# Performance work log

Hardware: AMD Instinct MI355X
Metric: run time of the kernel (lower is better)

Reference implementation:

```python
"""One inference step (DEPTH layers) of a hybrid decoder trunk serving a prompt group and a sample group with the same weights.

Trunk: even layers = parallel head groups of a multi-scale causal pooling mixer (A) and a chunked causal spatial-gating MLP (B) behind one combined input projection and one output projection; odd layers = short gated convolution mixer (C). Every mixer branch carries its own SiLU gate path (Mamba-style widening, no separate channel mixer). Every layer then cross-attends (4 heads) into 256 memory tokens. Pre-RMSNorm, plain residual adds, final RMSNorm. No positional encoding (all mixers are position-aware by construction).

Inputs:
  x_prompt    (BATCH, SEQ, D_MODEL)          prompt tokens, positions 0..SEQ-1
  x_sample    (DEC_BATCH, DEC_SEQ, D_MODEL)  new tokens at positions PAST_LEN..PAST_LEN+DEC_SEQ-1
  mem_prompt  (BATCH, N_MEM, D_MODEL)        memory tokens of the prompt group
  state_pool  (N_EVEN, DEC_BATCH, POOL_CTX, W_A)   last 15 pooling-input rows per even layer
  state_conv  (N_ODD, DEC_BATCH, CONV_CTX, W_C)    last 2 convolution-input rows per odd layer
  cache_mem_k (DEPTH, DEC_BATCH, N_MEM, XA_HEADS, XA_HD)  memory keys per layer
  cache_mem_v (DEPTH, DEC_BATCH, N_MEM, XA_HEADS, XA_HD)  memory values per layer
  followed by the weights.
N_EVEN = (DEPTH + 1) // 2, N_ODD = DEPTH // 2.

Output tuple:
  y_prompt          (BATCH, SEQ, D_MODEL)
  y_sample          (DEC_BATCH, DEC_SEQ, D_MODEL)
  new_pool_prompt   (N_EVEN, BATCH, POOL_CTX, W_A)
  new_pool_sample   (N_EVEN, DEC_BATCH, POOL_CTX, W_A)
  new_conv_prompt   (N_ODD, BATCH, CONV_CTX, W_C)
  new_conv_sample   (N_ODD, DEC_BATCH, CONV_CTX, W_C)
  new_sgu_v_sample  (N_EVEN, DEC_BATCH, DEC_SEQ, W_B)   normalised v rows opening the new 128-chunk
  new_mem_k_prompt  (DEPTH, BATCH, N_MEM, XA_HEADS, XA_HD)
  new_mem_v_prompt  (DEPTH, BATCH, N_MEM, XA_HEADS, XA_HD)
"""
import jax, jax.numpy as jnp
from jax import lax

D_MODEL = 1024
BATCH = 8
SEQ = 2048
DEPTH = 4
DEC_BATCH = 128
DEC_SEQ = 1
PAST_LEN = 16384

W_A = D_MODEL
W_B = D_MODEL
W_C = 2 * D_MODEL
POOL_WINDOWS = (2, 4, 8, 16)
POOL_GROUPS = 4
POOL_GW = W_A // POOL_GROUPS
POOL_CTX = 15
SGU_GROUPS = 4
SGU_GW = W_B // SGU_GROUPS
CHUNK = 128
CONV_WIDTH = 3
CONV_CTX = CONV_WIDTH - 1
N_MEM = 256
XA_HEADS = 4
XA_HD = D_MODEL // XA_HEADS
EPS = 1e-6


def rms_norm(x, g):
    xf = x.astype(jnp.float32)
    y = xf * lax.rsqrt(jnp.mean(xf * xf, axis=-1, keepdims=True) + EPS)
    return (y * g.astype(jnp.float32)).astype(x.dtype)


def causal_multi_pool(ext, n_new, pos0):
    """ext: (b, POOL_CTX + n_new, W_A), context rows then new rows.
    Returns trailing-window mean minus the token for the n_new rows, per channel group."""
    n_ctx = ext.shape[1] - n_new
    cs = jnp.cumsum(ext.astype(jnp.float32), axis=1)
    cs = jnp.pad(cs, ((0, 0), (1, 0), (0, 0)))
    pos = pos0 + jnp.arange(n_new)
    outs = []
    for g, w in enumerate(POOL_WINDOWS):
        sl = slice(g * POOL_GW, (g + 1) * POOL_GW)
        hi = cs[:, n_ctx + 1:n_ctx + 1 + n_new, sl]
        lo = cs[:, n_ctx + 1 - w:n_ctx + 1 - w + n_new, sl]
        cnt = jnp.minimum(pos + 1, w).astype(jnp.float32)[None, :, None]
        outs.append((hi - lo) / cnt)
    mean = jnp.concatenate(outs, axis=-1)
    return (mean - ext[:, n_ctx:].astype(jnp.float32)).astype(ext.dtype)


def chunk_spatial_mix(v, w_s, b_s):
    """v: (b, L, W_B); sequence starts on a chunk boundary. Causal per-chunk position mixing per head group."""
    b, L, _ = v.shape
    n_chunks = -(-L // CHUNK)
    lp = n_chunks * CHUNK
    vp = jnp.pad(v, ((0, 0), (0, lp - L), (0, 0))).reshape(b, n_chunks, CHUNK, SGU_GROUPS, SGU_GW)
    mask = jnp.tril(jnp.ones((CHUNK, CHUNK), dtype=bool))
    w = jnp.where(mask[None], w_s, jnp.zeros_like(w_s))
    mixed = jnp.einsum('gts,bnsgc->bntgc', w, vp) + b_s.T[None, None, :, :, None]
    return mixed.reshape(b, lp, W_B)[:, :L]


def pool_sgu_mixer(h, pool_buf, pos0, w_in, pool_maps, pool_scale, sgu_w, sgu_b, sgu_g, w_out):
    """h: (b, L, D). Returns mixer output, new pooling buffer, normalised v rows."""
    b, L, _ = h.shape
    z = h @ w_in
    xa = z[..., :W_A]
    ga = z[..., W_A:2 * W_A]
    u = z[..., 2 * W_A:2 * W_A + W_B]
    v = z[..., 2 * W_A + W_B:2 * W_A + 2 * W_B]
    gb = z[..., 2 * W_A + 2 * W_B:]
    ext = jnp.concatenate([pool_buf, xa], axis=1)
    pooled = causal_multi_pool(ext, L, pos0).reshape(b, L, POOL_GROUPS, POOL_GW)
    ya = jnp.einsum('blgc,gcd->blgd', pooled, pool_maps).reshape(b, L, W_A) * pool_scale
    ya = ya * jax.nn.silu(ga)
    vn = rms_norm(v, sgu_g)
    yb = u * chunk_spatial_mix(vn, sgu_w, sgu_b) * jax.nn.silu(gb)
    out = jnp.concatenate([ya, yb], axis=-1) @ w_out
    return out, ext[:, -POOL_CTX:], vn


def short_conv_mixer(h, conv_buf, w_in, conv_w, w_out):
    """h: (b, L, D). y = W_out(B * conv3(C * x) * silu(g))."""
    L = h.shape[1]
    z = h @ w_in
    bg = z[..., :W_C]
    cg = z[..., W_C:2 * W_C]
    xc = z[..., 2 * W_C:3 * W_C]
    g = z[..., 3 * W_C:]
    ext = jnp.concatenate([conv_buf, cg * xc], axis=1)
    y = conv_w[0] * ext[:, 0:L] + conv_w[1] * ext[:, 1:L + 1] + conv_w[2] * ext[:, 2:L + 2]
    out = (bg * y * jax.nn.silu(g)) @ w_out
    return out, ext[:, -CONV_CTX:]


def memory_kv(mem, g, w_k, w_v):
    b, m, _ = mem.shape
    mn = rms_norm(mem, g)
    k = (mn @ w_k).reshape(b, m, XA_HEADS, XA_HD)
    v = (mn @ w_v).reshape(b, m, XA_HEADS, XA_HD)
    return k, v


def cross_attend(h, k, v, w_q, w_o):
    b, L, _ = h.shape
    q = (h @ w_q).reshape(b, L, XA_HEADS, XA_HD)
    s = jnp.einsum('blhd,bmhd->bhlm', q, k).astype(jnp.float32) * (XA_HD ** -0.5)
    p = jax.nn.softmax(s, axis=-1).astype(v.dtype)
    o = jnp.einsum('bhlm,bmhd->blhd', p, v).reshape(b, L, D_MODEL)
    return o @ w_o


def setup_inputs(seed: int = 0) -> dict:
    key = jax.random.key(seed)
    ks = jax.random.split(key, 26)
    n_even = (DEPTH + 1) // 2
    n_odd = DEPTH // 2

    def nrm(k, shape, scale=1.0):
        return jax.random.normal(k, shape, jnp.float32) * scale

    return {
        "x_prompt": nrm(ks[0], (BATCH, SEQ, D_MODEL)),
        "x_sample": nrm(ks[1], (DEC_BATCH, DEC_SEQ, D_MODEL)),
        "mem_prompt": nrm(ks[2], (BATCH, N_MEM, D_MODEL)),
        "state_pool": nrm(ks[3], (n_even, DEC_BATCH, POOL_CTX, W_A)),
        "state_conv": nrm(ks[4], (n_odd, DEC_BATCH, CONV_CTX, W_C)),
        "cache_mem_k": nrm(ks[5], (DEPTH, DEC_BATCH, N_MEM, XA_HEADS, XA_HD)),
        "cache_mem_v": nrm(ks[6], (DEPTH, DEC_BATCH, N_MEM, XA_HEADS, XA_HD)),
        "norm_mix_g": 1.0 + nrm(ks[7], (DEPTH, D_MODEL), 0.05),
        "norm_xattn_g": 1.0 + nrm(ks[8], (DEPTH, D_MODEL), 0.05),
        "norm_mem_g": 1.0 + nrm(ks[9], (DEPTH, D_MODEL), 0.05),
        "w_in_ab": nrm(ks[10], (n_even, D_MODEL, 2 * W_A + 3 * W_B), D_MODEL ** -0.5),
        "pool_maps": nrm(ks[11], (n_even, POOL_GROUPS, POOL_GW, POOL_GW), POOL_GW ** -0.5),
        "pool_scale": 0.5 + nrm(ks[12], (n_even, W_A), 0.05),
        "sgu_w": nrm(ks[13], (n_even, SGU_GROUPS, CHUNK, CHUNK), CHUNK ** -0.5),
        "sgu_b": 1.0 + nrm(ks[14], (n_even, SGU_GROUPS, CHUNK), 0.1),
        "sgu_g": 1.0 + nrm(ks[15], (n_even, W_B), 0.05),
        "w_out_ab": nrm(ks[16], (n_even, W_A + W_B, D_MODEL), (W_A + W_B) ** -0.5),
        "w_in_c": nrm(ks[17], (n_odd, D_MODEL, 4 * W_C), D_MODEL ** -0.5),
        "conv_w": nrm(ks[18], (n_odd, CONV_WIDTH, W_C), CONV_WIDTH ** -0.5),
        "w_out_c": nrm(ks[19], (n_odd, W_C, D_MODEL), W_C ** -0.5),
        "w_q": nrm(ks[20], (DEPTH, D_MODEL, D_MODEL), D_MODEL ** -0.5),
        "w_k": nrm(ks[21], (DEPTH, D_MODEL, D_MODEL), D_MODEL ** -0.5),
        "w_v": nrm(ks[22], (DEPTH, D_MODEL, D_MODEL), D_MODEL ** -0.5),
        "w_o": nrm(ks[23], (DEPTH, D_MODEL, D_MODEL), D_MODEL ** -0.5),
        "norm_final_g": 1.0 + nrm(ks[24], (D_MODEL,), 0.05),
    }


def reference(x_prompt, x_sample, mem_prompt, state_pool, state_conv, cache_mem_k, cache_mem_v,
              norm_mix_g, norm_xattn_g, norm_mem_g, w_in_ab, pool_maps, pool_scale, sgu_w, sgu_b,
              sgu_g, w_out_ab, w_in_c, conv_w, w_out_c, w_q, w_k, w_v, w_o, norm_final_g):
    bp = x_prompt.shape[0]
    xp, xs = x_prompt, x_sample
    pool_p, pool_s, conv_p, conv_s, vrows_s, mem_k_p, mem_v_p = [], [], [], [], [], [], []
    for i in range(DEPTH):
        j = i // 2
        hp = rms_norm(xp, norm_mix_g[i])
        hs = rms_norm(xs, norm_mix_g[i])
        if i % 2 == 0:
            prm = (w_in_ab[j], pool_maps[j], pool_scale[j], sgu_w[j], sgu_b[j], sgu_g[j], w_out_ab[j])
            zero_buf = jnp.zeros((bp, POOL_CTX, W_A), xp.dtype)
            op, buf_p, _ = pool_sgu_mixer(hp, zero_buf, 0, *prm)
            os_, buf_s, v_s = pool_sgu_mixer(hs, state_pool[j], PAST_LEN, *prm)
            pool_p.append(buf_p)
            pool_s.append(buf_s)
            vrows_s.append(v_s)
        else:
            zero_buf = jnp.zeros((bp, CONV_CTX, W_C), xp.dtype)
            op, buf_p = short_conv_mixer(hp, zero_buf, w_in_c[j], conv_w[j], w_out_c[j])
            os_, buf_s = short_conv_mixer(hs, state_conv[j], w_in_c[j], conv_w[j], w_out_c[j])
            conv_p.append(buf_p)
            conv_s.append(buf_s)
        xp = xp + op
        xs = xs + os_
        kp, vp = memory_kv(mem_prompt, norm_mem_g[i], w_k[i], w_v[i])
        mem_k_p.append(kp)
        mem_v_p.append(vp)
        xp = xp + cross_attend(rms_norm(xp, norm_xattn_g[i]), kp, vp, w_q[i], w_o[i])
        xs = xs + cross_attend(rms_norm(xs, norm_xattn_g[i]), cache_mem_k[i], cache_mem_v[i], w_q[i], w_o[i])
    y_prompt = rms_norm(xp, norm_final_g)
    y_sample = rms_norm(xs, norm_final_g)
    return (y_prompt, y_sample, jnp.stack(pool_p), jnp.stack(pool_s), jnp.stack(conv_p), jnp.stack(conv_s),
            jnp.stack(vrows_s), jnp.stack(mem_k_p), jnp.stack(mem_v_p))
```

## Files before the change

kernel.hip:

```cpp
#include <hip/hip_runtime.h>
#include <cstdio>
#include <cstdint>
#ifndef REP_MASK
#define REP_MASK 0
#endif
__device__ __forceinline__ int hw_lane() { int l; asm volatile("v_mbcnt_lo_u32_b32 %0, -1, 0\n\tv_mbcnt_hi_u32_b32 %0, -1, %0" : "=v"(l)); return l; }
namespace pg8 {
#define PG8_LAS __attribute__((address_space(3)))
typedef unsigned short bf16_t;
typedef short bf16x8 __attribute__((ext_vector_type(8)));
typedef float f32x4 __attribute__((ext_vector_type(4)));
typedef unsigned u32x4 __attribute__((ext_vector_type(4)));
constexpr int BM = 256, BK = 64, HALF = 128, HTB = HALF * BK * 2  , STAGE_BYTES = 8 * HTB, NXCD = 8, WGM = 8;

__host__ __device__ __forceinline__ int lds_byte(int r, int c) { const int st = (r >> 4) * 2 + (c >> 5), rr = r & 15, cc = c & 31, ob = rr * 64 + cc * 2; return st * 1024 + (ob ^ (((ob >> 9) & 1) << 5)); }
__host__ __device__ __forceinline__ void stage_rc(int b, int& R, int& C) { const int st = b / 1024, sb = b % 1024, swz = sb ^ (((sb >> 9) & 1) << 5); R = (st >> 1) * 16 + swz / 64; C = (st & 1) * 32 + (swz % 64) / 2; }
__host__ __device__ __forceinline__ int perm32(int rho) { const int n = rho >> 4, i = rho & 15; return 8 * (i >> 2) + 4 * n + (i & 3); }

struct Unit { int pm, pn; };
struct Gemm { const bf16_t* A; const bf16_t* Bt; int M, N, K; };

struct StaticOrder {
    int nM, nN, nwg, G, c;
    __host__ __device__ __forceinline__ void init(int M, int N, int G_, int c_) { nM = M / BM; nN = N / BM; nwg = nM * nN; G = G_; c = c_; }
// ... 142 lines not shown
constexpr int D = 1024, MP = 16384, MS = 128, SEQ = 2048, NBATCH = 8, NMEM = 256, MMEM = 2048, DEPTH = 4;
constexpr int NAB = 5120, NC = 8192;
constexpr float EPS = 1e-6f;
constexpr float QSCALE = 0.0625f * 1.4426950408889634f;

constexpr size_t O_Y = 0, O_YS = O_Y + (size_t)MP * D, O_POOLP = O_YS + (size_t)MS * D, O_POOLS = O_POOLP + 2 * 8 * 15 * 1024,
                 O_CONVP = O_POOLS + (size_t)2 * 128 * 15 * 1024, O_CONVS = O_CONVP + 2 * 8 * 2 * 2048, O_SGUV = O_CONVS + (size_t)2 * 128 * 2 * 2048,
                 O_MEMK = O_SGUV + 2 * 128 * 1024, O_MEMV = O_MEMK + (size_t)4 * MMEM * D, O_END = O_MEMV + (size_t)4 * MMEM * D;
static_assert(O_END == 39239680, "output size");

constexpr size_t MiB = 1u << 20;
constexpr size_t WS_CTL = 0, CTL_ZERO_BYTES = 1 * MiB;
constexpr size_t WS_AB1 = 2 * MiB, WS_C1 = 22 * MiB, WS_AB2 = 54 * MiB, WS_C2 = 62 * MiB, WS_WQ = 70 * MiB, WS_WKV = 78 * MiB, WS_WO = 94 * MiB, WS_PMT = 102 * MiB;
constexpr size_t WS_XB = 104 * MiB;
constexpr size_t WS_RSQ = 137 * MiB, WS_VSQ = 138 * MiB;
constexpr size_t WS_SMALL = 139 * MiB;
constexpr size_t WS_Z = 140 * MiB;
constexpr size_t WS_A2 = 268 * MiB;
constexpr size_t WS_Q = 332 * MiB, WS_O = 364 * MiB;
constexpr size_t WS_MEMB = 396 * MiB, WS_KB = 400 * MiB, WS_VB = 416 * MiB;
constexpr size_t WS_XS = 432 * MiB, WS_SZ = 433 * MiB, WS_SA2 = 437 * MiB, WS_SQ = 438 * MiB, WS_SO = 439 * MiB, WS_SIDE = 440 * MiB  , WS_END = 444 * MiB;
constexpr int CW_BAR = 4096, CW_RANK = 8192;

constexpr int RING_BYTES = 131072, LDSCTL_OFF = RING_BYTES, MISC_OFF = LDSCTL_OFF + 320, HALO_OFF = RING_BYTES + 1024  , RSTD_OFF = HALO_OFF + 8192  , LDS_BYTES = 147456;

#define LDS_WAIT() asm volatile("s_waitcnt lgkmcnt(0)" ::: "memory")
#define LDS_BARRIER() asm volatile("s_waitcnt lgkmcnt(0)\n\ts_barrier" ::: "memory")

#define XB_TMO      128
#define XB_XCNT(j)  (256  + 64 * (j))
#define XB_XSUB(j)  (1280 + 64 * (j))
#define XB_XGEN(j)  (2304 + 64 * (j))
#define XB_TOP      3328
#define XB_TOPGEN   3392
#define XCD_BAR_WORDS 3456
#define XB_SPIN_CAP (1u << 18)

__device__ __forceinline__ unsigned xb_ld(unsigned* p)              { return __hip_atomic_load(p, __ATOMIC_RELAXED, __HIP_MEMORY_SCOPE_AGENT); }
__device__ __forceinline__ unsigned xb_add(unsigned* p, unsigned v) { return __hip_atomic_fetch_add(p, v, __ATOMIC_RELAXED, __HIP_MEMORY_SCOPE_AGENT); }
__device__ __forceinline__ unsigned xb_xcc_id() { return (unsigned)__builtin_amdgcn_s_getreg((3 << 11) | 20) & 0xFu; }
#define XB_SPIN(cond, bar) do { unsigned _sp = 0; while (cond) { __builtin_amdgcn_s_sleep(1); \
    if ((++_sp & 255u) == 0u) { if (xb_ld(&(bar)[XB_TMO])) break; if (_sp > XB_SPIN_CAP) { atomicAdd(&(bar)[XB_TMO], 1u); break; } } } } while (0)

struct XcdBarrier {
    int wave;
    unsigned* bar; unsigned x;
    volatile LAS unsigned* st;
// ... 135 lines not shown
                        f32x4 v0 = acc[ai][bj][m][0] * rs, v1 = acc[ai][bj][m][1] * rs;
                        if (kind == 1) { v0 = silu4(v0); v1 = silu4(v1); }
                        if (kind == 2) ss += dot4(v0, v0) + dot4(v1, v1);
                        *(u32x4*)(dst + bj * 128) = pack8(v0, v1);
                        if (kind == 0 && (row & 2047) >= 2033) {
                            float* po = pool_out + ((size_t)(row >> 11) * 15 + ((row & 2047) - 2033)) * 1024 + (tile & 3) * 256 + bj * 128 + cw;
                            *(f32x4*)po = v0; *(f32x4*)(po + 4) = v1;
                        }
                    }
                    if (kind == 2) { ss += shx(ss, 16, 16 * fq + fr); ss += shx(ss, 32, 16 * fq + fr); if (fq == 0) vsq[(size_t)row * 16 + (tile - 8) * 4 + wc] = ss; }
                } else {
                    const int cb = tile - 12;
                    bf16_t* dst = Z + (size_t)3 * MP * D + (size_t)row * D + cb * 128 + cw;
                    const f32x4 u0 = acc[ai][0][m][0] * rs, u1 = acc[ai][0][m][1] * rs, g0 = acc[ai][1][m][0] * rs, g1 = acc[ai][1][m][1] * rs;
                    *(u32x4*)dst = pack8(u0 * silu4(g0), u1 * silu4(g1));
                }
            }
    }
};
__device__ __forceinline__ float dpp_shr1(float old, float v) { return __builtin_bit_cast(float, __builtin_amdgcn_update_dpp(__builtin_bit_cast(int, old), __builtin_bit_cast(int, v), 0x111, 0xf, 0xf, false)); }
__device__ __forceinline__ float dpp_shr2(float old, float v) { return __builtin_bit_cast(float, __builtin_amdgcn_update_dpp(__builtin_bit_cast(int, old), __builtin_bit_cast(int, v), 0x112, 0xf, 0xf, false)); }
struct EpiG1Odd {
    static constexpr bool PERM = true, AFTER_DRAIN = false, REP_EPI = false;
    const float* rsq; bf16_t* A2; const float* cw; float* conv_out; float* side; LAS float* halo; LAS const float* rtab; int pm0;
    __device__ __forceinline__ void operator()(const f32x4 (&acc)[2][2][4][2], const Unit& u, int wr, int wc, int fr_, int fq_) const {
        int fr = fr_, fq = fq_; asm volatile("" : "+v"(fr), "+v"(fq));
        const int chl = wc * 16 + 4 * fq, ch = u.pn * 64 + chl;
        const f32x4 w0 = *(const f32x4*)(cw + ch), w1 = *(const f32x4*)(cw + 2048 + ch), w2 = *(const f32x4*)(cw + 4096 + ch);
        f32x4 e[2][4]; float rsv[2][4];
#pragma unroll
        for (int ai = 0; ai < 2; ++ai)
#pragma unroll
            for (int m = 0; m < 4; ++m) {
                const int rb = 8 * ai + 4 * wr + m, row = u.pm * 256 + 16 * rb + fr;
                const float rs = u.pm == pm0 ? rtab[16 * rb + fr] : rstd16(rsq + (size_t)row * 16); rsv[ai][m] = rs;
                e[ai][m] = (acc[ai][0][m][0] * rs) * (acc[ai][0][m][1] * rs);
                if (fr >= 14) *(LAS f32x4*)(halo + (rb * 2 + (fr - 14)) * 64 + chl) = e[ai][m];
                if (m & 1) asm volatile("" ::: "memory");
            }
        asm volatile("s_waitcnt lgkmcnt(0)" ::: "memory"); __builtin_amdgcn_s_barrier(); asm volatile("" ::: "memory");
        float* sd = side + (size_t)u.pm * 6 * 2048 + ch;
#pragma unroll
        for (int ai = 0; ai < 2; ++ai)
#pragma unroll
            for (int m = 0; m < 4; ++m) {
                const int rb = 8 * ai + 4 * wr + m, row = u.pm * 256 + 16 * rb + fr;
                const float rs = rsv[ai][m];
                const f32x4 sg = (acc[ai][1][m][0] * rs) * silu4(acc[ai][1][m][1] * rs);
                f32x4 h0 = (f32x4){0.f, 0.f, 0.f, 0.f}, h1 = h0;
                if (rb > 0) { h0 = *(const LAS f32x4*)(halo + ((rb - 1) * 2 + 0) * 64 + chl); h1 = *(const LAS f32x4*)(halo + ((rb - 1) * 2 + 1) * 64 + chl); }
                const f32x4 hx = fr == 0 ? h0 : h1, ev = e[ai][m];
// ... 7 lines not shown
                if (rb == 15 && fr >= 14) {
                    *(f32x4*)(sd + (2 + fr - 14) * 2048) = ev;
                    if ((u.pm & 7) == 7) *(f32x4*)(conv_out + ((size_t)(u.pm >> 3) * 2 + (fr - 14)) * 2048 + ch) = ev;
                }
            }
    }
};
__device__ __forceinline__ void conv_fixup(const float* side, const float* cw, bf16_t* A2, int pm, int tid) {
    if ((pm & 7) == 0) return;
    const int ch = 4 * tid;
    const float* sp = side + (size_t)(pm - 1) * 6 * 2048 + ch; const float* sc = side + (size_t)pm * 6 * 2048 + ch;
    const f32x4 em2 = *(const f32x4*)(sp + 2 * 2048), em1 = *(const f32x4*)(sp + 3 * 2048), e0 = *(const f32x4*)sc, e1 = *(const f32x4*)(sc + 2048), s0 = *(const f32x4*)(sc + 4 * 2048), s1 = *(const f32x4*)(sc + 5 * 2048);
    const f32x4 w0 = *(const f32x4*)(cw + ch), w1 = *(const f32x4*)(cw + 2048 + ch), w2 = *(const f32x4*)(cw + 4096 + ch);
    *(u32x2*)(A2 + (size_t)(pm * 256) * 2048 + ch) = pack4(s0 * (w0 * em2 + w1 * em1 + w2 * e0));
    *(u32x2*)(A2 + (size_t)(pm * 256 + 1) * 2048 + ch) = pack4(s1 * (w0 * em1 + w1 * e0 + w2 * e1));
}
struct EpiRes {
    static constexpr bool PERM = true, AFTER_DRAIN = false, REP_EPI = false;
    bf16_t* xb; float* rsq;
    __device__ __forceinline__ void operator()(const f32x4 (&acc)[2][2][4][2], const Unit& u, int wr, int wc, int fr_, int fq_) const {
        int fr = fr_, fq = fq_; asm volatile("" : "+v"(fr), "+v"(fq));
        const int cw = wc * 32 + 8 * fq;
#pragma unroll
        for (int ai = 0; ai < 2; ++ai)
#pragma unroll
            for (int m = 0; m < 4; ++m) {
                const int row = u.pm * 256 + ai * 128 + wr * 64 + m * 16 + fr;
                float ss = 0.f;
#pragma unroll
                for (int bj = 0; bj < 2; ++bj) {
                    bf16_t* p = xb + (size_t)row * D + u.pn * 256 + bj * 128 + cw;
                    f32x4 b0, b1; unpack8(*(const u32x4*)p, b0, b1);
                    const u32x4 wv = pack8(b0 + acc[ai][bj][m][0], b1 + acc[ai][bj][m][1]);
                    *(u32x4*)p = wv;
                    f32x4 r0, r1; unpack8(wv, r0, r1);
                    ss += dot4(r0, r0) + dot4(r1, r1);
                }
                ss += shx(ss, 16, 16 * fq + fr); ss += shx(ss, 32, 16 * fq + fr);
                if (fq == 0) rsq[(size_t)row * 16 + u.pn * 4 + wc] = ss;
            }
    }
};
struct EpiProbe {
    static constexpr bool PERM = true, AFTER_DRAIN = false, REP_EPI = false;
    bf16_t* O; int ldc;
    __device__ __forceinline__ void operator()(const f32x4 (&acc)[2][2][4][2], const Unit& u, int wr, int wc, int fr_, int fq_) const {
        int fr = fr_, fq = fq_; asm volatile("" : "+v"(fr), "+v"(fq));
        const int cw = wc * 32 + 8 * fq;
#pragma unroll
        for (int ai = 0; ai < 2; ++ai)
#pragma unroll
            for (int m = 0; m < 4; ++m) {
                const int row = u.pm * 256 + ai * 128 + wr * 64 + m * 16 + fr;
#pragma unroll
                for (int bj = 0; bj < 2; ++bj) *(u32x4*)(O + (size_t)row * ldc + u.pn * 256 + bj * 128 + cw) = pack8(acc[ai][bj][m][0], acc[ai][bj][m][1]);
            }
    }
};
struct EpiQ {
    static constexpr bool PERM = true, AFTER_DRAIN = false, REP_EPI = false;
    const float* rsq; bf16_t* Q; LAS const float* rtab; int pm0;
    __device__ __forceinline__ void operator()(const f32x4 (&acc)[2][2][4][2], const Unit& u, int wr, int wc, int fr_, int fq_) const {
        int fr = fr_, fq = fq_; asm volatile("" : "+v"(fr), "+v"(fq));
// ... 15 lines not shown
    __device__ __forceinline__ void operator()(const f32x4 (&acc)[2][2][4][2], const Unit& u, int wr, int wc, int fr_, int fq_) const {
        int fr = fr_, fq = fq_; asm volatile("" : "+v"(fr), "+v"(fq));
        const int layer = u.pn >> 3, isv = (u.pn >> 2) & 1, cw = (u.pn & 3) * 256 + wc * 32 + 8 * fq;
        float* of = (isv ? outv : outk) + (size_t)layer * MMEM * D; bf16_t* ob = (isv ? vb : kb) + (size_t)layer * MMEM * D;
#pragma unroll
        for (int ai = 0; ai < 2; ++ai)
#pragma unroll
            for (int m = 0; m < 4; ++m) {
                const int row = u.pm * 256 + ai * 128 + wr * 64 + m * 16 + fr;
                const float rs = rstdm[row];
#pragma unroll
                for (int bj = 0; bj < 2; ++bj) {
                    const size_t off = (size_t)row * D + bj * 128 + cw;
                    const f32x4 v0 = acc[ai][bj][m][0] * rs, v1 = acc[ai][bj][m][1] * rs;
                    *(f32x4*)(of + off) = v0; *(f32x4*)(of + off + 4) = v1;
                    *(u32x4*)(ob + off) = pack8(v0, v1);
                }
            }
    }
};

__device__ __forceinline__ void p0_tr_item(const float* W, int ldw, int k0, int srccol, const float* gk, float sc, bf16_t* WT, int K, int dstn0, LAS float* scr, int lane) {
    float v[32];
    const float* wp = W + (size_t)(k0 + (lane >> 5)) * ldw + srccol;
#pragma unroll
    for (int i = 0; i < 32; ++i) v[i] = wp[(size_t)(2 * i) * ldw];
#pragma unroll
    for (int i = 0; i < 32; ++i) scr[(2 * i + (lane >> 5)) * 33 + (lane & 31)] = v[i];
    LDS_WAIT(); asm volatile("" ::: "memory");
    const int c = lane & 7;
    f32x4 g0 = (f32x4){sc, sc, sc, sc}, g1 = g0;
    if (gk) { g0 = *(const f32x4*)(gk + k0 + 8 * c) * sc; g1 = *(const f32x4*)(gk + k0 + 8 * c + 4) * sc; }
#pragma unroll
    for (int jj = 0; jj < 4; ++jj) {
        const int n = (lane >> 3) + 8 * jj; const LAS float* s = scr + (8 * c) * 33 + n;
        u32x4 o; o.x = cvt_pk_bf16(s[0 * 33] * g0[0], s[1 * 33] * g0[1]); o.y = cvt_pk_bf16(s[2 * 33] * g0[2], s[3 * 33] * g0[3]); o.z = cvt_pk_bf16(s[4 * 33] * g1[0], s[5 * 33] * g1[1]); o.w = cvt_pk_bf16(s[6 * 33] * g1[2], s[7 * 33] * g1[3]);
        *(u32x4*)(WT + (size_t)(dstn0 + n) * K + k0 + 8 * c) = o;
    }
    LDS_WAIT(); asm volatile("" ::: "memory");
}
__device__ __forceinline__ void p0_tr_matrix(const float* W, int ldw, int K, int Nd, const float* gk, float sc, bf16_t* WT, int perm, int r, LAS float* scr, int lane) {
    const int nblk = Nd / 32, kb = r / nblk, nb = r % nblk, dstn0 = 32 * nb, dn = dstn0 + (lane & 31);
    const int srccol = perm == 0 ? dn : (perm == 1 ? src_even(dn) : src_odd(dn));
    p0_tr_item(W, ldw, 64 * kb, srccol, gk, sc, WT, K, dstn0, scr, lane);
}
__device__ __forceinline__ float p0_row(const float* src, bf16_t* dst, float* copy, int lane) {
    const f32x4* xr = (const f32x4*)src + lane;
    f32x4 v[4]; float s = 0.f;
#pragma unroll
    for (int jj = 0; jj < 4; ++jj) { v[jj] = xr[64 * jj]; s += dot4(v[jj], v[jj]); }
    s = wave_sum(s, lane);
    u32x2* o8 = (u32x2*)dst + lane;
#pragma unroll
    for (int jj = 0; jj < 4; ++jj) o8[64 * jj] = pack4(v[jj]);
    if (copy) {
// ... 247 lines not shown
                    }
            }
            if (c < 7) ATT_LSTORE((c + 1) & 1);
            __syncthreads();
        }
#pragma unroll
        for (int dt = 0; dt < 16; ++dt) *(u32x2*)(((bf16_t*)(F.ws + WS_O)) + rowq * D + h * 256 + 16 * dt + 4 * fq) = pack4(Oa[dt] * inv);
#undef ATT_GLOAD
#undef ATT_LSTORE
    }
}

template <class Epi>
__device__ __forceinline__ void skinny_gemm(Frame& F0, const bf16_t* A, const bf16_t* Bt, int N, int K, const Epi& E) {
    Frame F = launder(F0);
    LAS unsigned char* lds = F.lds;
    const int tid = F.tid, lane = F.lane, w = F.wave, fr = lane & 15, fq = lane >> 4;
    const int nstrips = N / 32, kslice = K / 8, nks = kslice / 32;
    for (int strip = F.bx; strip < nstrips; strip += F.G) {
        f32x4 acc[8][2];
#pragma unroll
        for (int mt = 0; mt < 8; ++mt) { acc[mt][0] = (f32x4){0.f, 0.f, 0.f, 0.f}; acc[mt][1] = (f32x4){0.f, 0.f, 0.f, 0.f}; }
        const bf16_t* ap = A + (size_t)fr * K + w * kslice + 8 * fq; const bf16_t* bp = Bt + (size_t)(strip * 32 + fr) * K + w * kslice + 8 * fq;
#pragma unroll 2
        for (int ks = 0; ks < nks; ++ks) {
            const bf16x8 B0 = *(const bf16x8*)(bp + 32 * ks), B1 = *(const bf16x8*)(bp + (size_t)16 * K + 32 * ks);
#pragma unroll
            for (int mt = 0; mt < 8; ++mt) {
                const bf16x8 Af = *(const bf16x8*)(ap + (size_t)(16 * mt) * K + 32 * ks);
                acc[mt][0] = MFMA16(B0, Af, acc[mt][0]); acc[mt][1] = MFMA16(B1, Af, acc[mt][1]);
            }
        }
#pragma unroll
        for (int mt = 0; mt < 8; ++mt)
#pragma unroll
            for (int nt = 0; nt < 2; ++nt) *(LAS f32x4*)(lds + ((size_t)((w * 128 + 16 * mt + fr) * 32 + 16 * nt + 4 * fq)) * 4) = acc[mt][nt];
        __syncthreads();
        const int row = tid >> 2, cq = tid & 3;
        f32x4 s0 = (f32x4){0.f, 0.f, 0.f, 0.f}, s1 = s0;
#pragma unroll
        for (int ww = 0; ww < 8; ++ww) { const LAS f32x4* p = (const LAS f32x4*)(lds + ((size_t)((ww * 128 + row) * 32 + 8 * cq)) * 4); s0 += p[0]; s1 += p[1]; }
        E(row, strip, strip * 32 + 8 * cq, s0, s1);
        __syncthreads();
    }
}
struct SEpiZ {
    const float* rsqs; float* SZ; int ldz, mode;
    __device__ __forceinline__ void operator()(int row, int strip, int col, f32x4 s0, f32x4 s1) const {
        const float rs = rstd32(rsqs + row * 32); const int oc0 = mode == 0 ? src_even(col) : src_odd(col), oc1 = mode == 0 ? src_even(col + 4) : src_odd(col + 4);
        float* p = SZ + (size_t)row * ldz; *(f32x4*)(p + oc0) = s0 * rs; *(f32x4*)(p + oc1) = s1 * rs;
    }
};
struct SEpiRes {
    float* xs; bf16_t* xb; float* rsqs;
// ... 18 lines not shown
    const float* z = ((float*)(F.ws + WS_SZ)) + (size_t)b * 8192;
    float vv[2], ss = 0.f;
#pragma unroll
    for (int k = 0; k < 2; ++k) { vv[k] = z[3072 + tid + 512 * k]; ss += vv[k] * vv[k]; }
    ss = wave_sum(ss, lane); if (lane == 0) red[w] = ss;
#pragma unroll
    for (int k = 0; k < 2; ++k) {
        const int c = tid + 512 * k, g = c >> 8, win = 2 << g; const float xa = z[c];
        const float* st = FIN(3) + ((size_t)(j * 128 + b) * 15) * 1024 + c;
        float s = xa; for (int r = 16 - win; r < 15; ++r) s += st[(size_t)r * 1024];
        pl[c] = s / (float)win - xa;
        float* po = F.out + O_POOLS + ((size_t)(j * 128 + b) * 15) * 1024 + c;
        for (int r = 0; r < 14; ++r) po[(size_t)r * 1024] = st[(size_t)(r + 1) * 1024];
        po[(size_t)14 * 1024] = xa;
    }
    __syncthreads();
    float tot = 0.f;
#pragma unroll
    for (int i = 0; i < 8; ++i) tot += red[i];
    const float rv = rsqrtf(tot * (1.0f / D) + EPS);
#pragma unroll
    for (int k = 0; k < 2; ++k) {
        const int d = tid + 512 * k, g = d >> 8, dd = d & 255;
        const float* pm = FIN(11) + (size_t)(j * 4 + g) * 65536 + dd; const LAS float* pg = pl + g * 256;
        float a = 0.f;
#pragma unroll 8
        for (int c = 0; c < 256; ++c) a += pg[c] * pm[(size_t)c * 256];
        const float ya = a * FIN(12)[j * 1024 + d] * silu_f(z[1024 + d]);
        const float vn = vv[k] * rv * FIN(15)[j * 1024 + d];
        F.out[O_SGUV + (size_t)(j * 128 + b) * 1024 + d] = vn;
        const float mixed = FIN(13)[(size_t)(j * 4 + g) * 16384] * vn + FIN(14)[(j * 4 + g) * 128];
        const float yb = z[2048 + d] * mixed * silu_f(z[4096 + d]);
        ((bf16_t*)(F.ws + WS_SA2))[(size_t)b * 2048 + d] = (bf16_t)(cvt_pk_bf16(ya, 0.f) & 0xffffu); ((bf16_t*)(F.ws + WS_SA2))[(size_t)b * 2048 + 1024 + d] = (bf16_t)(cvt_pk_bf16(yb, 0.f) & 0xffffu);
    }
    __syncthreads();
}
__device__ __forceinline__ void sample_conv_odd(Frame& F0, int j, int b) {
    Frame F = launder(F0);
    const int tid = F.tid;
    const float* z = ((float*)(F.ws + WS_SZ)) + (size_t)b * 8192;
    const float* cw = FIN(18) + (size_t)j * 3 * 2048;
#pragma unroll
    for (int k = 0; k < 4; ++k) {
        const int c = tid + 512 * k;
        const float e = z[2048 + c] * z[4096 + c];
        const float s0 = FIN(4)[((size_t)(j * 128 + b) * 2 + 0) * 2048 + c], s1 = FIN(4)[((size_t)(j * 128 + b) * 2 + 1) * 2048 + c];
        const float y = cw[c] * s0 + cw[2048 + c] * s1 + cw[4096 + c] * e;
        ((bf16_t*)(F.ws + WS_SA2))[(size_t)b * 2048 + c] = (bf16_t)(cvt_pk_bf16(z[c] * y * silu_f(z[6144 + c]), 0.f) & 0xffffu);
        float* po = F.out + O_CONVS + ((size_t)(j * 128 + b) * 2) * 2048 + c; po[0] = s1; po[2048] = e;
    }
// ... 170 lines not shown
        }
#pragma unroll
        for (int dt = 0; dt < 16; ++dt) *(u32x2*)(((bf16_t*)(F.ws + WS_O)) + rowq * D + h * 256 + 16 * dt + 4 * fq) = pack4(Oa[dt] * inv);
#undef ATT_GLOAD
#undef ATT_LSTORE
    }
#undef FA_SLOAD
    *(LAS f32x4*)(red + w * 512 + 4 * lane) = a0; *(LAS f32x4*)(red + w * 512 + 256 + 4 * lane) = a1;
    __syncthreads();
    {
        float o = 0.f;
#pragma unroll
        for (int ww = 0; ww < 8; ++ww) o += red[ww * 512 + tid];
        ((bf16_t*)(F.ws + WS_SO))[(size_t)sb * D + hp * 512 + tid] = (bf16_t)(cvt_pk_bf16(o, 0.f) & 0xffffu);
    }
    __syncthreads();
}
__device__ __forceinline__ void final_norm(Frame& F0) {
    Frame F = launder(F0);
    const int gw = F.bx * NWAVES + F.wave, NGW = F.G * NWAVES, lane = F.lane;
    f32x4 g[4];
#pragma unroll
    for (int jj = 0; jj < 4; ++jj) g[jj] = ((const f32x4*)FIN(24) + lane)[64 * jj];
    for (int m = gw; m < MP + MS; m += NGW) {
        f32x4 v[4]; float s = 0.f;
        if (m < MP) {
            const u32x2* src = (const u32x2*)(((bf16_t*)(F.ws + WS_XB)) + (size_t)m * D) + lane;
#pragma unroll
            for (int jj = 0; jj < 4; ++jj) v[jj] = unpack4(src[64 * jj]);
        } else {
            const f32x4* src = (const f32x4*)(((float*)(F.ws + WS_XS)) + (size_t)(m - MP) * D) + lane;
#pragma unroll
            for (int jj = 0; jj < 4; ++jj) v[jj] = src[64 * jj];
        }
#pragma unroll
        for (int jj = 0; jj < 4; ++jj) s += dot4(v[jj], v[jj]);
        float* dst = m < MP ? F.out + O_Y + (size_t)m * D : F.out + O_YS + (size_t)(m - MP) * D;
        const float rs = rsqrtf(wave_sum(s, lane) * (1.0f / D) + EPS);
#pragma unroll
        for (int jj = 0; jj < 4; ++jj) ((f32x4*)dst + lane)[64 * jj] = v[jj] * rs * g[jj];
    }
}

struct Args { const float* in[25]; float* out; unsigned char* ws; int ph_lo, ph_hi; };
#define REP(bit) for (int rep_ = 0; rep_ < 1 + ((REP_MASK >> (bit)) & 1); ++rep_)
#ifndef XCD_VID
#define XCD_VID 0
#endif
#ifndef MK_SPLIT
#define MK_SPLIT 0
#endif
__global__ void __launch_bounds__(NWAVES * 64, 2) fwd(Args args) {
    extern __shared__ __attribute__((aligned(16))) unsigned char lds_raw[];
    Frame F0;
    F0.lds = (LAS unsigned char*)lds_raw;
    F0.tid = threadIdx.x; F0.lane = F0.tid & 63; F0.wave = __builtin_amdgcn_readfirstlane(F0.tid >> 6); F0.G = gridDim.x; F0.bx = blockIdx.x;
    F0.in = (in_tab_t)__builtin_amdgcn_kernarg_segment_ptr();     F0.out = args.out; F0.ws = args.ws;
    for (int u = F0.tid; u < (LDS_BYTES - LDSCTL_OFF) / 4; u += NWAVES * 64) ((LAS unsigned*)(F0.lds + LDSCTL_OFF))[u] = 0u;
    __syncthreads();
    XcdBarrier bar; bar.wave = F0.wave; bar.bar = (unsigned*)(args.ws + WS_CTL) + CW_BAR; bar.x = 0; bar.st = nullptr;
    if (!MK_SPLIT) bar = xcd_barrier_post((unsigned*)(args.ws + WS_CTL) + CW_BAR, (volatile LAS unsigned*)(F0.lds + MISC_OFF) + 8, F0.wave);
    unsigned* rankw = (unsigned*)(args.ws + WS_CTL) + CW_RANK;
    const unsigned my_xcc = xb_xcc_id();
// ... 36 lines not shown
        pg8::Gemm g{((bf16_t*)(F.ws + WS_MEMB)), ((bf16_t*)(F.ws + WS_WKV)), MMEM, 8192, D}; pg8::StaticOrder S; S.init(MMEM, 8192, F.G, (int)F.vid);
        EpiMemKV E{((float*)(F.ws + WS_SMALL + 65536)), F.out + O_MEMK, F.out + O_MEMV, ((bf16_t*)(F.ws + WS_KB)), ((bf16_t*)(F.ws + WS_VB))};
        REP(1) pg8::gemm_phase<EpiMemKV, pg8::StaticOrder, true, true>(F.lds, g, S, E, F.wave);
    } PH_END
#pragma unroll 1
    for (int l = 0; l < DEPTH; ++l) {
        const int j = l >> 1;
        if ((l & 1) == 0) {
            PH_BEGIN {
                pg8::Gemm g{((bf16_t*)(F.ws + WS_XB)), ((bf16_t*)(F.ws + WS_AB1)) + (size_t)j * NAB * D, MP, NAB, D}; pg8::StaticOrder S; S.init(MP, NAB, F.G, (int)F.vid);
                Unit u0{0, 0}; S.next(0, u0); rstd_table(((float*)(F.ws + WS_RSQ)), u0.pm, (LAS float*)(F.lds + RSTD_OFF), F.tid);
                EpiG1Even E{((float*)(F.ws + WS_RSQ)), ((bf16_t*)(F.ws + WS_Z)), ((float*)(F.ws + WS_VSQ)), F.out + O_POOLP + (size_t)j * 8 * 15 * 1024, (LAS const float*)(F.lds + RSTD_OFF), u0.pm};
                REP(2) pg8::gemm_phase<EpiG1Even, pg8::StaticOrder, true, true>(F.lds, g, S, E, F.wave);
                SEpiZ SE{((float*)(F.ws + WS_SMALL)), ((float*)(F.ws + WS_SZ)), 8192, 0};
                REP(3) skinny_gemm<SEpiZ>(F, ((bf16_t*)(F.ws + WS_XB)) + (size_t)MP * D, ((bf16_t*)(F.ws + WS_AB1)) + (size_t)j * NAB * D, NAB, D, SE);
            } PH_END
            PH_BEGIN {
                REP(4) for (int un = F.bx; un < 256; un += F.G) { if ((un & 1) == 0) sgu_chunk(F, j, un >> 1); else pool_chunk(F, j, un >> 1); }
                REP(5) for (int b = F.bx; b < MS; b += F.G) sample_mix_even(F, j, b);
            } PH_END
        } else {
            PH_BEGIN {
                pg8::Gemm g{((bf16_t*)(F.ws + WS_XB)), ((bf16_t*)(F.ws + WS_C1)) + (size_t)j * NC * D, MP, NC, D}; pg8::StaticOrder S; S.init(MP, NC, F.G, (int)F.vid);
                Unit u0{0, 0}; S.next(0, u0); rstd_table(((float*)(F.ws + WS_RSQ)), u0.pm, (LAS float*)(F.lds + RSTD_OFF), F.tid);
                EpiG1Odd E{((float*)(F.ws + WS_RSQ)), ((bf16_t*)(F.ws + WS_A2)), FIN(18) + (size_t)j * 3 * 2048, F.out + O_CONVP + (size_t)j * 8 * 2 * 2048, ((float*)(F.ws + WS_SIDE)), (LAS float*)(F.lds + HALO_OFF), (LAS const float*)(F.lds + RSTD_OFF), u0.pm};
                REP(6) pg8::gemm_phase<EpiG1Odd, pg8::StaticOrder, true, true>(F.lds, g, S, E, F.wave);
                SEpiZ SE{((float*)(F.ws + WS_SMALL)), ((float*)(F.ws + WS_SZ)), 8192, 1};
                REP(3) skinny_gemm<SEpiZ>(F, ((bf16_t*)(F.ws + WS_XB)) + (size_t)MP * D, ((bf16_t*)(F.ws + WS_C1)) + (size_t)j * NC * D, NC, D, SE);
            } PH_END
            PH_BEGIN {
                REP(5) for (int b = F.bx; b < MS; b += F.G) sample_conv_odd(F, j, b);
            } PH_END
        }
        PH_BEGIN {
            const bf16_t* W2 = ((l & 1) ? ((bf16_t*)(F.ws + WS_C2)) : ((bf16_t*)(F.ws + WS_AB2))) + (size_t)j * D * 2048;
            pg8::Gemm g{((bf16_t*)(F.ws + WS_A2)), W2, MP, D, 2048}; pg8::StaticOrder S; S.init(MP, D, F.G, (int)F.vid);
            if (l & 1) { Unit fu; for (int i = 0; S.next(i, fu); ++i) conv_fixup(((float*)(F.ws + WS_SIDE)), FIN(18) + (size_t)j * 3 * 2048, ((bf16_t*)(F.ws + WS_A2)), fu.pm, F.tid); asm volatile("s_waitcnt vmcnt(0)" ::: "memory"); __syncthreads(); }
            EpiRes E{((bf16_t*)(F.ws + WS_XB)), ((float*)(F.ws + WS_RSQ))};
            pg8::gemm_phase<EpiRes, pg8::StaticOrder, true, true>(F.lds, g, S, E, F.wave);
            SEpiRes SE{((float*)(F.ws + WS_XS)), ((bf16_t*)(F.ws + WS_XB)) + (size_t)MP * D, ((float*)(F.ws + WS_SMALL))};
            skinny_gemm<SEpiRes>(F, ((bf16_t*)(F.ws + WS_SA2)), W2, D, 2048, SE);
        } PH_END
        PH_BEGIN {
            pg8::Gemm g{((bf16_t*)(F.ws + WS_XB)), ((bf16_t*)(F.ws + WS_WQ)) + (size_t)l * D * D, MP, D, D}; pg8::StaticOrder S; S.init(MP, D, F.G, (int)F.vid);
            Unit u0{0, 0}; S.next(0, u0); rstd_table(((float*)(F.ws + WS_RSQ)), u0.pm, (LAS float*)(F.lds + RSTD_OFF), F.tid);
            EpiQ E{((float*)(F.ws + WS_RSQ)), ((bf16_t*)(F.ws + WS_Q)), (LAS const float*)(F.lds + RSTD_OFF), u0.pm};
            REP(8) pg8::gemm_phase<EpiQ, pg8::StaticOrder, true, true>(F.lds, g, S, E, F.wave);
            SEpiQ SE{((float*)(F.ws + WS_SMALL)), ((float*)(F.ws + WS_SQ))};
// ... 46 lines not shown
```

Measured before the change: 2.282 ms.

## Batch loads in epilogues, skinny GEMM, pooling mix, final norm; stage conv weights in LDS

```diff
diff --git a/kernel.hip b/kernel.hip
--- a/kernel.hip
+++ b/kernel.hip
@@ -188,7 +188,7 @@
 constexpr size_t WS_XS = 432 * MiB, WS_SZ = 433 * MiB, WS_SA2 = 437 * MiB, WS_SQ = 438 * MiB, WS_SO = 439 * MiB, WS_SIDE = 440 * MiB  , WS_END = 444 * MiB;
 constexpr int CW_BAR = 4096, CW_RANK = 8192;
 
-constexpr int RING_BYTES = 131072, LDSCTL_OFF = RING_BYTES, MISC_OFF = LDSCTL_OFF + 320, HALO_OFF = RING_BYTES + 1024  , RSTD_OFF = HALO_OFF + 8192  , LDS_BYTES = 147456;
+constexpr int RING_BYTES = 131072, LDSCTL_OFF = RING_BYTES, MISC_OFF = LDSCTL_OFF + 320, HALO_OFF = RING_BYTES + 1024  , RSTD_OFF = HALO_OFF + 8192  , CWL_OFF = RSTD_OFF + 1024  , LDS_BYTES = 155648;
 
 #define LDS_WAIT() asm volatile("s_waitcnt lgkmcnt(0)" ::: "memory")
 #define LDS_BARRIER() asm volatile("s_waitcnt lgkmcnt(0)\n\ts_barrier" ::: "memory")
@@ -370,11 +370,14 @@
 __device__ __forceinline__ float dpp_shr2(float old, float v) { return __builtin_bit_cast(float, __builtin_amdgcn_update_dpp(__builtin_bit_cast(int, old), __builtin_bit_cast(int, v), 0x112, 0xf, 0xf, false)); }
 struct EpiG1Odd {
     static constexpr bool PERM = true, AFTER_DRAIN = false, REP_EPI = false;
-    const float* rsq; bf16_t* A2; const float* cw; float* conv_out; float* side; LAS float* halo; LAS const float* rtab; int pm0;
+    const float* rsq; bf16_t* A2; const float* cw; float* conv_out; float* side; LAS float* halo; LAS const float* rtab; int pm0; LAS const float* cwl; int pn0;
     __device__ __forceinline__ void operator()(const f32x4 (&acc)[2][2][4][2], const Unit& u, int wr, int wc, int fr_, int fq_) const {
         int fr = fr_, fq = fq_; asm volatile("" : "+v"(fr), "+v"(fq));
         const int chl = wc * 16 + 4 * fq, ch = u.pn * 64 + chl;
-        const f32x4 w0 = *(const f32x4*)(cw + ch), w1 = *(const f32x4*)(cw + 2048 + ch), w2 = *(const f32x4*)(cw + 4096 + ch);
+        f32x4 w0, w1, w2;
+        { const int ui = (u.pn - pn0) >> 2;
+          if (u.pm == pm0 && ui >= 0 && ui < 8 && ((u.pn - pn0) & 3) == 0) { w0 = *(const LAS f32x4*)(cwl + (ui * 3 + 0) * 64 + chl); w1 = *(const LAS f32x4*)(cwl + (ui * 3 + 1) * 64 + chl); w2 = *(const LAS f32x4*)(cwl + (ui * 3 + 2) * 64 + chl); }
+          else { w0 = *(const f32x4*)(cw + ch); w1 = *(const f32x4*)(cw + 2048 + ch); w2 = *(const f32x4*)(cw + 4096 + ch); } }
         f32x4 e[2][4]; float rsv[2][4];
 #pragma unroll
         for (int ai = 0; ai < 2; ++ai)
@@ -428,23 +431,28 @@
         int fr = fr_, fq = fq_; asm volatile("" : "+v"(fr), "+v"(fq));
         const int cw = wc * 32 + 8 * fq;
 #pragma unroll
-        for (int ai = 0; ai < 2; ++ai)
+        for (int ai = 0; ai < 2; ++ai) {
+            u32x4 old[4][2];
+#pragma unroll
+            for (int m = 0; m < 4; ++m)
+#pragma unroll
+                for (int bj = 0; bj < 2; ++bj) old[m][bj] = *(const u32x4*)(xb + (size_t)(u.pm * 256 + ai * 128 + wr * 64 + m * 16 + fr) * D + u.pn * 256 + bj * 128 + cw);
 #pragma unroll
             for (int m = 0; m < 4; ++m) {
                 const int row = u.pm * 256 + ai * 128 + wr * 64 + m * 16 + fr;
                 float ss = 0.f;
 #pragma unroll
                 for (int bj = 0; bj < 2; ++bj) {
-                    bf16_t* p = xb + (size_t)row * D + u.pn * 256 + bj * 128 + cw;
-                    f32x4 b0, b1; unpack8(*(const u32x4*)p, b0, b1);
+                    f32x4 b0, b1; unpack8(old[m][bj], b0, b1);
                     const u32x4 wv = pack8(b0 + acc[ai][bj][m][0], b1 + acc[ai][bj][m][1]);
-                    *(u32x4*)p = wv;
+                    *(u32x4*)(xb + (size_t)row * D + u.pn * 256 + bj * 128 + cw) = wv;
                     f32x4 r0, r1; unpack8(wv, r0, r1);
                     ss += dot4(r0, r0) + dot4(r1, r1);
                 }
                 ss += shx(ss, 16, 16 * fq + fr); ss += shx(ss, 32, 16 * fq + fr);
                 if (fq == 0) rsq[(size_t)row * 16 + u.pn * 4 + wc] = ss;
             }
+        }
     }
 };
 struct EpiProbe {
@@ -506,15 +514,15 @@
 
 __device__ __forceinline__ void p0_tr_item(const float* W, int ldw, int k0, int srccol, const float* gk, float sc, bf16_t* WT, int K, int dstn0, LAS float* scr, int lane) {
     float v[32];
-    const float* wp = W + (size_t)(k0 + (lane >> 5)) * ldw + srccol;
-#pragma unroll
-    for (int i = 0; i < 32; ++i) v[i] = wp[(size_t)(2 * i) * ldw];
-#pragma unroll
-    for (int i = 0; i < 32; ++i) scr[(2 * i + (lane >> 5)) * 33 + (lane & 31)] = v[i];
-    LDS_WAIT(); asm volatile("" ::: "memory");
     const int c = lane & 7;
     f32x4 g0 = (f32x4){sc, sc, sc, sc}, g1 = g0;
     if (gk) { g0 = *(const f32x4*)(gk + k0 + 8 * c) * sc; g1 = *(const f32x4*)(gk + k0 + 8 * c + 4) * sc; }
+    const float* wp = W + (size_t)(k0 + (lane >> 5)) * ldw + srccol;
+#pragma unroll
+    for (int i = 0; i < 32; ++i) v[i] = wp[(size_t)(2 * i) * ldw];
+#pragma unroll
+    for (int i = 0; i < 32; ++i) scr[(2 * i + (lane >> 5)) * 33 + (lane & 31)] = v[i];
+    LDS_WAIT(); asm volatile("" ::: "memory");
 #pragma unroll
     for (int jj = 0; jj < 4; ++jj) {
         const int n = (lane >> 3) + 8 * jj; const LAS float* s = scr + (8 * c) * 33 + n;
@@ -808,14 +816,18 @@
 #pragma unroll
         for (int mt = 0; mt < 8; ++mt) { acc[mt][0] = (f32x4){0.f, 0.f, 0.f, 0.f}; acc[mt][1] = (f32x4){0.f, 0.f, 0.f, 0.f}; }
         const bf16_t* ap = A + (size_t)fr * K + w * kslice + 8 * fq; const bf16_t* bp = Bt + (size_t)(strip * 32 + fr) * K + w * kslice + 8 * fq;
-#pragma unroll 2
-        for (int ks = 0; ks < nks; ++ks) {
-            const bf16x8 B0 = *(const bf16x8*)(bp + 32 * ks), B1 = *(const bf16x8*)(bp + (size_t)16 * K + 32 * ks);
-#pragma unroll
-            for (int mt = 0; mt < 8; ++mt) {
-                const bf16x8 Af = *(const bf16x8*)(ap + (size_t)(16 * mt) * K + 32 * ks);
-                acc[mt][0] = MFMA16(B0, Af, acc[mt][0]); acc[mt][1] = MFMA16(B1, Af, acc[mt][1]);
-            }
+        for (int kb = 0; kb < nks; kb += 4) {
+            bf16x8 Bf[4][2], Af[4][8];
+#pragma unroll
+            for (int k4 = 0; k4 < 4; ++k4) {
+                Bf[k4][0] = *(const bf16x8*)(bp + 32 * (kb + k4)); Bf[k4][1] = *(const bf16x8*)(bp + (size_t)16 * K + 32 * (kb + k4));
+#pragma unroll
+                for (int mt = 0; mt < 8; ++mt) Af[k4][mt] = *(const bf16x8*)(ap + (size_t)(16 * mt) * K + 32 * (kb + k4));
+            }
+#pragma unroll
+            for (int k4 = 0; k4 < 4; ++k4)
+#pragma unroll
+                for (int mt = 0; mt < 8; ++mt) { acc[mt][0] = MFMA16(Bf[k4][0], Af[k4][mt], acc[mt][0]); acc[mt][1] = MFMA16(Bf[k4][1], Af[k4][mt], acc[mt][1]); }
         }
 #pragma unroll
         for (int mt = 0; mt < 8; ++mt)
@@ -880,10 +892,16 @@
 #pragma unroll
     for (int k = 0; k < 2; ++k) {
         const int d = tid + 512 * k, g = d >> 8, dd = d & 255;
-        const float* pm = FIN(11) + (size_t)(j * 4 + g) * 65536 + dd; const LAS float* pg = pl + g * 256;
+        const bf16_t* pm = ((bf16_t*)(F.ws + WS_PMT)) + (size_t)(j * 4 + g) * 65536 + (size_t)dd * 256; const LAS float* pg = pl + g * 256;
         float a = 0.f;
-#pragma unroll 8
-        for (int c = 0; c < 256; ++c) a += pg[c] * pm[(size_t)c * 256];
+#pragma unroll
+        for (int hb = 0; hb < 2; ++hb) {
+            u32x4 pr[16];
+#pragma unroll
+            for (int i = 0; i < 16; ++i) pr[i] = *(const u32x4*)(pm + hb * 128 + i * 8);
+#pragma unroll
+            for (int i = 0; i < 16; ++i) { f32x4 p0, p1; unpack8(pr[i], p0, p1); const LAS float* q = pg + hb * 128 + i * 8; a += dot4(p0, *(const LAS f32x4*)q) + dot4(p1, *(const LAS f32x4*)(q + 4)); }
+        }
         const float ya = a * FIN(12)[j * 1024 + d] * silu_f(z[1024 + d]);
         const float vn = vv[k] * rv * FIN(15)[j * 1024 + d];
         F.out[O_SGUV + (size_t)(j * 128 + b) * 1024 + d] = vn;
@@ -1100,23 +1118,31 @@
     f32x4 g[4];
 #pragma unroll
     for (int jj = 0; jj < 4; ++jj) g[jj] = ((const f32x4*)FIN(24) + lane)[64 * jj];
-    for (int m = gw; m < MP + MS; m += NGW) {
-        f32x4 v[4]; float s = 0.f;
-        if (m < MP) {
-            const u32x2* src = (const u32x2*)(((bf16_t*)(F.ws + WS_XB)) + (size_t)m * D) + lane;
-#pragma unroll
-            for (int jj = 0; jj < 4; ++jj) v[jj] = unpack4(src[64 * jj]);
-        } else {
-            const f32x4* src = (const f32x4*)(((float*)(F.ws + WS_XS)) + (size_t)(m - MP) * D) + lane;
-#pragma unroll
-            for (int jj = 0; jj < 4; ++jj) v[jj] = src[64 * jj];
-        }
-#pragma unroll
-        for (int jj = 0; jj < 4; ++jj) s += dot4(v[jj], v[jj]);
-        float* dst = m < MP ? F.out + O_Y + (size_t)m * D : F.out + O_YS + (size_t)(m - MP) * D;
-        const float rs = rsqrtf(wave_sum(s, lane) * (1.0f / D) + EPS);
-#pragma unroll
-        for (int jj = 0; jj < 4; ++jj) ((f32x4*)dst + lane)[64 * jj] = v[jj] * rs * g[jj];
+    for (int m0 = 2 * gw; m0 < MP + MS; m0 += 2 * NGW) {
+        f32x4 v[2][4];
+#pragma unroll
+        for (int r = 0; r < 2; ++r) {
+            const int m = m0 + r;
+            if (m < MP) {
+                const u32x2* src = (const u32x2*)(((bf16_t*)(F.ws + WS_XB)) + (size_t)m * D) + lane;
+#pragma unroll
+                for (int jj = 0; jj < 4; ++jj) v[r][jj] = unpack4(src[64 * jj]);
+            } else {
+                const f32x4* src = (const f32x4*)(((float*)(F.ws + WS_XS)) + (size_t)(m - MP) * D) + lane;
+#pragma unroll
+                for (int jj = 0; jj < 4; ++jj) v[r][jj] = src[64 * jj];
+            }
+        }
+#pragma unroll
+        for (int r = 0; r < 2; ++r) {
+            const int m = m0 + r; float s = 0.f;
+#pragma unroll
+            for (int jj = 0; jj < 4; ++jj) s += dot4(v[r][jj], v[r][jj]);
+            float* dst = m < MP ? F.out + O_Y + (size_t)m * D : F.out + O_YS + (size_t)(m - MP) * D;
+            const float rs = rsqrtf(wave_sum(s, lane) * (1.0f / D) + EPS);
+#pragma unroll
+            for (int jj = 0; jj < 4; ++jj) ((f32x4*)dst + lane)[64 * jj] = v[r][jj] * rs * g[jj];
+        }
     }
 }
 
@@ -1199,8 +1225,10 @@
         } else {
             PH_BEGIN {
                 pg8::Gemm g{((bf16_t*)(F.ws + WS_XB)), ((bf16_t*)(F.ws + WS_C1)) + (size_t)j * NC * D, MP, NC, D}; pg8::StaticOrder S; S.init(MP, NC, F.G, (int)F.vid);
-                Unit u0{0, 0}; S.next(0, u0); rstd_table(((float*)(F.ws + WS_RSQ)), u0.pm, (LAS float*)(F.lds + RSTD_OFF), F.tid);
-                EpiG1Odd E{((float*)(F.ws + WS_RSQ)), ((bf16_t*)(F.ws + WS_A2)), FIN(18) + (size_t)j * 3 * 2048, F.out + O_CONVP + (size_t)j * 8 * 2 * 2048, ((float*)(F.ws + WS_SIDE)), (LAS float*)(F.lds + HALO_OFF), (LAS const float*)(F.lds + RSTD_OFF), u0.pm};
+                Unit u0{0, 0}; S.next(0, u0);
+                for (int i = F.tid; i < 8 * 3 * 64; i += NWAVES * 64) { const int ui = i / 192, q = (i / 64) % 3, c = i & 63, pn = u0.pn + 4 * ui; ((LAS float*)(F.lds + CWL_OFF))[i] = pn < NC / 256 ? (FIN(18) + (size_t)j * 3 * 2048)[q * 2048 + pn * 64 + c] : 0.f; }
+                rstd_table(((float*)(F.ws + WS_RSQ)), u0.pm, (LAS float*)(F.lds + RSTD_OFF), F.tid);
+                EpiG1Odd E{((float*)(F.ws + WS_RSQ)), ((bf16_t*)(F.ws + WS_A2)), FIN(18) + (size_t)j * 3 * 2048, F.out + O_CONVP + (size_t)j * 8 * 2 * 2048, ((float*)(F.ws + WS_SIDE)), (LAS float*)(F.lds + HALO_OFF), (LAS const float*)(F.lds + RSTD_OFF), u0.pm, (LAS const float*)(F.lds + CWL_OFF), u0.pn};
                 REP(6) pg8::gemm_phase<EpiG1Odd, pg8::StaticOrder, true, true>(F.lds, g, S, E, F.wave);
                 SEpiZ SE{((float*)(F.ws + WS_SMALL)), ((float*)(F.ws + WS_SZ)), 8192, 1};
                 REP(3) skinny_gemm<SEpiZ>(F, ((bf16_t*)(F.ws + WS_XB)) + (size_t)MP * D, ((bf16_t*)(F.ws + WS_C1)) + (size_t)j * NC * D, NC, D, SE);
```

After: 2.240 ms. About the same (-1.8%).
